# Optimization experiments

Hardware: AMD Instinct MI355X
Metric: run time of the kernel (lower is better)

## Reference

```python
import math
import jax
import jax.numpy as jnp
from jax import lax

D_MODEL = 1024
BATCH = 16
SEQ = 4096
DEPTH = 1
DEC_BATCH = 16
DEC_SEQ = 2048

N_META = 16
D_FF = 2816
EPS = 1e-6
H_A = 8
DH_A = 64
DV_A = 2 * DH_A
Q_BLOCK = 128
N_BUCKETS = 32
MAX_DISTANCE = 128
H_R = 16
N_R = 64
C_R = H_R * N_R
R_W = 64
R_A = 64
R_G = 128
LNX_EPS = 64e-5
ATT_QK = H_A * 2 * DH_A
ATT_V = H_A * DV_A
ATT_COLS = 2 * ATT_QK + ATT_V
RW_SIZES = (C_R, C_R, C_R, R_W, R_W, R_A, R_A, R_G)
RW_COLS = sum(RW_SIZES)
GATE_COLS = 2 * D_MODEL
N_IN = ATT_COLS + RW_COLS + GATE_COLS


def _split(x, sizes):
    cuts, acc = [], 0
    for s in sizes[:-1]:
        acc += s
        cuts.append(acc)
    return jnp.split(x, cuts, axis=-1)


def _rmsnorm(x, g):
    xf = x.astype(jnp.float32)
    y = xf * lax.rsqrt(jnp.mean(xf * xf, axis=-1, keepdims=True) + EPS)
    return (y * g.astype(jnp.float32)).astype(x.dtype)


def _swiglu(x, w_gate, w_up, w_down):
    return (jax.nn.silu(x @ w_gate) * (x @ w_up)) @ w_down


def _rel_bucket(rel):
    nb = N_BUCKETS // 2
    max_exact = nb // 2
    n = jnp.abs(rel)
    nf = jnp.maximum(n, 1).astype(jnp.float32)
    large = max_exact + (jnp.log(nf / max_exact) / math.log(MAX_DISTANCE / max_exact) * (nb - max_exact)).astype(jnp.int32)
    large = jnp.minimum(large, nb - 1)
    return (rel > 0).astype(jnp.int32) * nb + jnp.where(n < max_exact, n, large)


def _diff_attention(q, k, v, lam, rel_bias):
    B, L = q.shape[0], q.shape[1]
    n_blk = -(-L // Q_BLOCK)
    Lp = n_blk * Q_BLOCK
    qb = jnp.pad(q, ((0, 0), (0, Lp - L), (0, 0), (0, 0), (0, 0)))
    qb = jnp.moveaxis(qb.reshape(B, n_blk, Q_BLOCK, H_A, 2, DH_A), 1, 0)
    k1, k2 = k[..., 0, :], k[..., 1, :]
    k_pos = jnp.arange(L, dtype=jnp.int32)
    scale = DH_A ** -0.5
    table = rel_bias.astype(jnp.float32)

    def block(args):
        q_blk, start = args
        q_pos = start + jnp.arange(Q_BLOCK, dtype=jnp.int32)
        bias = jnp.transpose(table[_rel_bucket(k_pos[None, :] - q_pos[:, None])], (2, 0, 1))
        s1 = jnp.einsum('bqhd,bkhd->bhqk', q_blk[..., 0, :], k1) * scale + bias
        s2 = jnp.einsum('bqhd,bkhd->bhqk', q_blk[..., 1, :], k2) * scale + bias
        p = jax.nn.softmax(s1, axis=-1) - lam * jax.nn.softmax(s2, axis=-1)
        return jnp.einsum('bhqk,bkhd->bqhd', p, v)

    starts = jnp.arange(n_blk, dtype=jnp.int32) * Q_BLOCK
    out = lax.map(block, (qb, starts))
    return jnp.moveaxis(out, 0, 1).reshape(B, Lp, H_A, DV_A)[:, :L]


def _diff_attn_branch(p, l, P):
    B, L = p.shape[0], p.shape[1]
    q, k, v = _split(p.astype(jnp.float32), (ATT_QK, ATT_QK, ATT_V))
    q = q.reshape(B, L, H_A, 2, DH_A)
    k = k.reshape(B, L, H_A, 2, DH_A)
    v = v.reshape(B, L, H_A, DV_A)
    lam_init = 0.8 - 0.6 * math.exp(-0.3 * l)
    lam = (jnp.exp(jnp.sum(P['attn_lambda_q1'][l].astype(jnp.float32) * P['attn_lambda_k1'][l]))
           - jnp.exp(jnp.sum(P['attn_lambda_q2'][l].astype(jnp.float32) * P['attn_lambda_k2'][l])) + lam_init)
    o = _diff_attention(q, k, v, lam, P['rel_bias'])
    o = _rmsnorm(o, P['attn_subln'][l]) * (1.0 - lam_init)
    return o.reshape(B, L, ATT_V) @ P['w_attn_branch'][l]


def _centred_shift_mix(p, mu_prev, mu_next):
    prev = jnp.pad(p, ((0, 0), (1, 0), (0, 0)))[:, :-1]
    nxt = jnp.pad(p, ((0, 0), (0, 1), (0, 0)))[:, 1:]
    return p + mu_prev * (prev - p) + mu_next * (nxt - p)


def _wkv7_scan(r, w, k, v, a, b, reverse):
    def step(S, inp):
        r_t, w_t, k_t, v_t, a_t, b_t = inp
        sa = jnp.einsum('bhvk,bhk->bhv', S, a_t)
        S = S * w_t[:, :, None, :] + sa[..., None] * b_t[:, :, None, :] + v_t[..., None] * k_t[:, :, None, :]
        return S, jnp.einsum('bhvk,bhk->bhv', S, r_t)

    xs = tuple(jnp.moveaxis(t, 1, 0) for t in (r, w, k, v, a, b))
    S0 = jnp.zeros((r.shape[0], H_R, N_R, N_R), jnp.float32)
    _, ys = lax.scan(step, S0, xs, reverse=reverse)
    return jnp.moveaxis(ys, 0, 1)


def _rwkv7_direction(rh, vh, k, kk, wd, ad, w0, w2, a0, a2, k_a, r_k, reverse):
    B, L = k.shape[0], k.shape[1]
    logw = -jax.nn.softplus(-(w0 + jnp.tanh(wd) @ w2)) - 0.5
    decay = jnp.exp(-jnp.exp(logw)).reshape(B, L, H_R, N_R)
    a = jax.nn.sigmoid(a0 + ad @ a2)
    kd = (k * (1.0 + (a - 1.0) * k_a)).reshape(B, L, H_R, N_R)
    ah = a.reshape(B, L, H_R, N_R)
    y = _wkv7_scan(rh, decay, kd, vh, -kk, kk * ah, reverse)
    bonus = jnp.sum(rh * kd * r_k, axis=-1, keepdims=True) * vh
    return y, bonus


def _rwkv7_branch(p, l, P):
    B, L = p.shape[0], p.shape[1]
    p = _centred_shift_mix(p.astype(jnp.float32), P['rw_mu_prev'][l], P['rw_mu_next'][l])
    r, k, v, wd_f, wd_b, ad_f, ad_b, gd = _split(p, RW_SIZES)
    g = jax.nn.sigmoid(gd) @ P['rw_g2'][l]
    kk = (k * P['rw_k_k'][l]).reshape(B, L, H_R, N_R)
    kk = kk / jnp.maximum(jnp.sqrt(jnp.sum(kk * kk, axis=-1, keepdims=True)), 1e-12)
    rh = r.reshape(B, L, H_R, N_R)
    vh = v.reshape(B, L, H_R, N_R)
    y_f, bonus_f = _rwkv7_direction(rh, vh, k, kk, wd_f, ad_f, P['rw_w0'][l, 0], P['rw_w2'][l, 0],
                                    P['rw_a0'][l, 0], P['rw_a2'][l, 0], P['rw_k_a'][l], P['rw_r_k'][l], False)
    y_b, bonus_b = _rwkv7_direction(rh, vh, k, kk, wd_b, ad_b, P['rw_w0'][l, 1], P['rw_w2'][l, 1],
                                    P['rw_a0'][l, 1], P['rw_a2'][l, 1], P['rw_k_a'][l], P['rw_r_k'][l], True)
    y = y_f + y_b
    mu = jnp.mean(y, axis=-1, keepdims=True)
    var = jnp.mean(jnp.square(y - mu), axis=-1, keepdims=True)
    y = ((y - mu) * lax.rsqrt(var + LNX_EPS)).reshape(B, L, C_R) * P['rw_lnx_w'][l] + P['rw_lnx_b'][l]
    y = y + (bonus_f + bonus_b).reshape(B, L, C_R)
    return (y * g) @ P['w_rw_branch'][l]


def _layer(x, l, P):
    dt = x.dtype
    h = x + (0.5 * _swiglu(_rmsnorm(x, P['ffn1_norm'][l]), P['ffn1_w_gate'][l], P['ffn1_w_up'][l], P['ffn1_w_down'][l])).astype(dt)
    u = _rmsnorm(h, P['mix_norm'][l])
    p_att, p_rw, p_gate = _split(u @ P['w_in'][l], (ATT_COLS, RW_COLS, GATE_COLS))
    y_att = _diff_attn_branch(p_att, l, P)
    y_rw = _rwkv7_branch(p_rw, l, P)
    g_att, g_rw = jnp.split(jax.nn.sigmoid(p_gate.astype(jnp.float32)), 2, axis=-1)
    merged = g_att * y_att + g_rw * y_rw
    h = h + (merged @ P['w_out'][l]).astype(dt)
    h = h + (0.5 * _swiglu(_rmsnorm(h, P['ffn2_norm'][l]), P['ffn2_w_gate'][l], P['ffn2_w_up'][l], P['ffn2_w_down'][l])).astype(dt)
    return h


def _encode(x, P):
    B = x.shape[0]
    meta = jnp.broadcast_to(P['meta_tokens'].astype(x.dtype)[None], (B, N_META, D_MODEL))
    h = jnp.concatenate([meta, x], axis=1)
    for l in range(DEPTH):
        h = _layer(h, l, P)
    return _rmsnorm(h, P['final_norm'])[:, N_META:]


def setup_inputs(seed: int = 0) -> dict:
    key = jax.random.key(seed)
    ks = iter(jax.random.split(key, 48))
    f32 = jnp.float32

    def nrm(shape, scale):
        return jax.random.normal(next(ks), shape, f32) * scale

    def gain(shape):
        return 1.0 + nrm(shape, 0.02)

    def unif(shape, lo, hi):
        return jax.random.uniform(next(ks), shape, f32, lo, hi)

    return {
        'x_prompt': nrm((BATCH, SEQ, D_MODEL), 1.0),
        'x_sample': nrm((DEC_BATCH, DEC_SEQ, D_MODEL), 1.0),
        'meta_tokens': nrm((N_META, D_MODEL), 1.0),
        'rel_bias': nrm((N_BUCKETS, H_A), 0.5),
        'ffn1_norm': gain((DEPTH, D_MODEL)),
        'ffn1_w_gate': nrm((DEPTH, D_MODEL, D_FF), D_MODEL ** -0.5),
        'ffn1_w_up': nrm((DEPTH, D_MODEL, D_FF), D_MODEL ** -0.5),
        'ffn1_w_down': nrm((DEPTH, D_FF, D_MODEL), D_FF ** -0.5),
        'mix_norm': gain((DEPTH, D_MODEL)),
        'w_in': nrm((DEPTH, D_MODEL, N_IN), D_MODEL ** -0.5),
        'attn_lambda_q1': nrm((DEPTH, DH_A), 0.1),
        'attn_lambda_k1': nrm((DEPTH, DH_A), 0.1),
        'attn_lambda_q2': nrm((DEPTH, DH_A), 0.1),
        'attn_lambda_k2': nrm((DEPTH, DH_A), 0.1),
        'attn_subln': gain((DEPTH, DV_A)),
        'w_attn_branch': nrm((DEPTH, ATT_V, D_MODEL), ATT_V ** -0.5),
        'rw_mu_prev': unif((DEPTH, RW_COLS), 0.0, 0.5),
        'rw_mu_next': unif((DEPTH, RW_COLS), 0.0, 0.5),
        'rw_w0': unif((DEPTH, 2, C_R), -6.0, -1.0),
        'rw_w2': nrm((DEPTH, 2, R_W, C_R), 0.5 * R_W ** -0.5),
        'rw_a0': nrm((DEPTH, 2, C_R), 0.5),
        'rw_a2': nrm((DEPTH, 2, R_A, C_R), 0.5 * R_A ** -0.5),
        'rw_g2': nrm((DEPTH, R_G, C_R), R_G ** -0.5),
        'rw_k_k': 0.85 + nrm((DEPTH, C_R), 0.02),
        'rw_k_a': gain((DEPTH, C_R)),
        'rw_r_k': nrm((DEPTH, H_R, N_R), 0.1),
        'rw_lnx_w': gain((DEPTH, C_R)),
        'rw_lnx_b': nrm((DEPTH, C_R), 0.02),
        'w_rw_branch': nrm((DEPTH, C_R, D_MODEL), C_R ** -0.5),
# ... rest of the reference not shown
```

## Files before the change

### kernel.hip

```cpp
#include <hip/hip_runtime.h>
#include <hip/hip_cooperative_groups.h>
#include <stdint.h>
#include <string.h>
#include <stdio.h>
namespace cg = cooperative_groups;

typedef unsigned short u16;
typedef short bf16x8 __attribute__((ext_vector_type(8)));
typedef float f32x16 __attribute__((ext_vector_type(16)));
typedef float f32x4 __attribute__((ext_vector_type(4)));
typedef float f32x2 __attribute__((ext_vector_type(2)));
typedef unsigned u32x4 __attribute__((ext_vector_type(4)));
typedef unsigned u32x2 __attribute__((ext_vector_type(2)));
typedef __bf16 bf16x2_t __attribute__((ext_vector_type(2)));
typedef _Float16 f16x2_t __attribute__((ext_vector_type(2)));

#define NIN 8576
#define FFD 2816
#define EPSN 1e-6f
#define LOG2E 1.4426950408889634f
#define NGROUPS 6
#define PH_PER_G 13
#define NMETA_PH 4
#define NPHASES (1 + NMETA_PH + NGROUPS * PH_PER_G)
// ... 87 lines not shown
    for (int i = 0; i < 8; ++i) w[i] = pk_bf16(tile[(kk + 2 * i) * 65 + n], tile[(kk + 2 * i + 1) * 65 + n]);
    const int ng = n0 + n;
    const int row = mode == 0 ? ng : ((ng >> 5) * 64 + (ng & 31) + (mode == 2 ? 32 : 0));
    u32x4* d = (u32x4*)(dst + (size_t)row * K + k0 + kk);
    d[0] = (u32x4){w[0], w[1], w[2], w[3]};
    d[1] = (u32x4){w[4], w[5], w[6], w[7]};
    __syncthreads();
  }
}

__device__ void phase_prep(CP& p, char* lds) {
  if (blockIdx.x == 0) {
    const int tid = ltid();
    for (int idx = tid; idx < 8 * 511; idx += 256) {
      const int hd = idx / 511, di = idx - hd * 511, d = di - 255;
      const int n = d < 0 ? -d : d;
      int bk;
      if (n < 8) bk = n;
      else {
        const float nf = (float)n;
        int large = 8 + (int)(logf(nf / 8.0f) / 2.772588722239781f * 8.0f);
        bk = large < 15 ? large : 15;
      }
      const int bucket = (d > 0 ? 16 : 0) + bk;
      p.lut[hd * 512 + di] = p.rel_bias[bucket * 8 + hd] * LOG2E;
    }
    if (tid == 0) {
      float s1 = 0.f, s2 = 0.f;
      for (int i = 0; i < 64; ++i) { s1 += p.lq1[i] * p.lk1[i]; s2 += p.lq2[i] * p.lk2[i]; }
      p.lam[0] = expf(s1) - expf(s2) + 0.2f;
    }
  }
  prep_transpose(p.ffn1_wg, 1024, FFD, p.W1A, p.ffn1_norm, 1, lds);
  prep_transpose(p.ffn1_wu, 1024, FFD, p.W1A, p.ffn1_norm, 2, lds);
  prep_transpose(p.ffn1_wd, FFD, 1024, p.WD1, nullptr, 0, lds);
  prep_transpose(p.w_in, 1024, NIN, p.WIN, p.mix_norm, 0, lds);
  prep_transpose(p.w_attn, 1024, 1024, p.WATT, nullptr, 0, lds);
  prep_transpose(p.w_rw, 1024, 1024, p.WRW, nullptr, 0, lds);
  prep_transpose(p.w_out, 1024, 1024, p.WOUT, nullptr, 0, lds);
  prep_transpose(p.ffn2_wg, 1024, FFD, p.W2A, p.ffn2_norm, 1, lds);
  prep_transpose(p.ffn2_wu, 1024, FFD, p.W2A, p.ffn2_norm, 2, lds);
  prep_transpose(p.ffn2_wd, FFD, 1024, p.WD2, nullptr, 0, lds);
  prep_transpose(p.rw_w2, 64, 1024, p.W2F, nullptr, 0, lds);
  prep_transpose(p.rw_w2 + 64 * 1024, 64, 1024, p.W2B, nullptr, 0, lds);
  prep_transpose(p.rw_a2, 64, 1024, p.A2F, nullptr, 0, lds);
  prep_transpose(p.rw_a2 + 64 * 1024, 64, 1024, p.A2B, nullptr, 0, lds);
  prep_transpose(p.rw_g2, 128, 1024, p.G2T, nullptr, 0, lds);
}

__device__ void phase_rows(CP& p, const Grp& G) {
  const int lane = ltid() & 63;
  const int nw = gridDim.x * 4;
  const int gw = blockIdx.x * 4 + (ltid() >> 6);
  for (int row = gw; row < G.Mx; row += nw) {
    const float* src = G.x + (size_t)row * 1024;
    float ss = 0.f;
#pragma unroll
    for (int i = 0; i < 4; ++i) {
      const f32x4 v = *(const f32x4*)(src + i * 256 + lane * 4);
      ss += v.x * v.x + v.y * v.y + v.z * v.z + v.w * v.w;
      u32x2 o = {pk_bf16(v.x, v.y), pk_bf16(v.z, v.w)};
      *(u32x2*)(p.HB + (size_t)row * 1024 + i * 256 + lane * 4) = o;
    }
    ss = wave_sum(ss);
    if (lane == 0) { p.ss0[row] = ss; p.ss1[row] = 0.f; p.ss2[row] = 0.f; p.ss3[row] = 0.f; }
  }
  if (G.meta) return;
  const int Lp = (G.L + 31) & ~31;
  for (int r = gw; r < G.nseq * 16; r += nw) {
    const int s = r >> 4, t = r & 15;
    const u16* srcp = p.PM + (size_t)t * NIN;
    u16* dstp = p.P + (size_t)(G.Mx + r) * NIN;
    for (int c = lane * 8; c < NIN; c += 512)
      if (c < 2048 || c >= 3072) *(u32x4*)(dstp + c) = *(const u32x4*)(srcp + c);
    const int pos = (t & ~12) | ((t & 4) << 1) | ((t & 8) >> 1);
    for (int c = lane; c < 1024; c += 64) p.VT[(size_t)(s * 1024 + c) * Lp + pos] = srcp[2048 + c];
  }
}

#define LAS __attribute__((address_space(3)))
#define XB_TMO      128
#define XB_XCNT(j)  (256  + 64 * (j))
#define XB_XSUB(j)  (1280 + 64 * (j))
#define XB_XGEN(j)  (2304 + 64 * (j))
#define XB_TOP      3328
#define XB_TOPGEN   3392
#define XCD_BAR_WORDS 3456
#define XB_SPIN_CAP (1u << 18)
__device__ __forceinline__ unsigned xb_ld(unsigned* p) { return __hip_atomic_load(p, __ATOMIC_RELAXED, __HIP_MEMORY_SCOPE_AGENT); }
__device__ __forceinline__ unsigned xb_add(unsigned* p, unsigned v) { return __hip_atomic_fetch_add(p, v, __ATOMIC_RELAXED, __HIP_MEMORY_SCOPE_AGENT); }
__device__ __forceinline__ unsigned xb_xcc_id() { return (unsigned)__builtin_amdgcn_s_getreg((3 << 11) | 20) & 0xFu; }
#define XB_SPIN(cond, bar) do { unsigned _sp = 0; while (cond) { __builtin_amdgcn_s_sleep(1); \
    if ((++_sp & 255u) == 0u) { if (xb_ld(&(bar)[XB_TMO])) break; if (_sp > XB_SPIN_CAP) { atomicAdd(&(bar)[XB_TMO], 1u); break; } } } } while (0)
struct XcdBarrier { unsigned* bar; unsigned x; volatile LAS unsigned* st; };
__device__ __forceinline__ XcdBarrier xcd_barrier_post(unsigned* bar, volatile LAS unsigned* st) {
  XcdBarrier b; b.bar = bar; b.x = xb_xcc_id(); b.st = st;
  if (threadIdx.x == 0) (void)xb_add(&bar[XB_XCNT(b.x)], 1u);
  return b;
}
__device__ __forceinline__ void xcd_barrier_complete(unsigned* bar, unsigned x, unsigned& nloc, unsigned& nx) {
  const unsigned G = gridDim.x * gridDim.y * gridDim.z;
  unsigned sum, cnt, mine, sp = 0u;
  for (;;) {
    sum = 0u; cnt = 0u; mine = 0u;
#pragma unroll
    for (unsigned j = 0; j < 16; ++j) { const unsigned c = xb_ld(&bar[XB_XCNT(j)]); sum += c; cnt += (c > 0u) ? 1u : 0u; mine = (j == x) ? c : mine; }
    if (sum == G) break;
    __builtin_amdgcn_s_sleep(1);
    if ((++sp & 255u) == 0u) { if (xb_ld(&bar[XB_TMO])) break; if (sp > XB_SPIN_CAP) { atomicAdd(&bar[XB_TMO], 1u); break; } }
  }
  nloc = mine > 0u ? mine : 1u; nx = cnt > 0u ? cnt : 1u;
}
__device__ __forceinline__ void xcd_barrier(const XcdBarrier& b) {
  asm volatile("s_waitcnt vmcnt(0)" ::: "memory");
  __syncthreads();
  if (threadIdx.x == 0) {
    unsigned* bar = b.bar;
    __builtin_amdgcn_s_waitcnt(0);
    unsigned nloc = b.st[0], nx = b.st[1];
    if (nloc == 0u) { xcd_barrier_complete(bar, b.x, nloc, nx); b.st[0] = nloc; b.st[1] = nx; }
    const unsigned old = xb_add(&bar[XB_XSUB(b.x)], 1u);
// ... 296 lines not shown
#pragma unroll
      for (int i = 0; i < 4; ++i) {
        float o[4];
#pragma unroll
        for (int j = 0; j < 4; ++j) {
          const float g = acc[0][tb][4 * i + j] * rs, u = acc[1][tb][4 * i + j] * rs;
          o[j] = g * sigm(g) * u;
        }
        *(u32x2*)(dst + 8 * i) = (u32x2){pk_bf16(o[0], o[1]), pk_bf16(o[2], o[3])};
      }
    }
  }
}

template <int MODE>
__device__ __forceinline__ void epi_resid(const f32x16 (&acc)[2][2], int nbase, int tbase, CP& p, const Grp& G) {
  const int lane = ltid() & 63, l32 = lane & 31, h = lane >> 5;
  const float scale = MODE == 1 ? 1.f : 0.5f;
  float* ssout = MODE == 0 ? p.ss1 : (MODE == 1 ? p.ss2 : p.ss3);
#pragma unroll
  for (int tb = 0; tb < 2; ++tb) {
    const int tok = tbase + tb * 32 + l32;
    const bool valid = tok < G.Mx;
    float sq = 0.f;
    if (valid) {
      float* hp = p.H + (size_t)tok * 1024;
      u16* hb = p.HB + (size_t)tok * 1024;
      const float* rp = G.x + (size_t)tok * 1024;
#pragma unroll
      for (int nb = 0; nb < 2; ++nb)
#pragma unroll
        for (int i = 0; i < 4; ++i) {
          const int n = nbase + nb * 32 + 8 * i + 4 * h;
          f32x4 r;
          if (MODE == 0) r = *(const f32x4*)(rp + n);
          else { const u32x2 rb = *(const u32x2*)(hb + n); r = (f32x4){bf_lo(rb.x), bf_hi(rb.x), bf_lo(rb.y), bf_hi(rb.y)}; }
          f32x4 v;
          v.x = r.x + scale * acc[nb][tb][4 * i + 0];
          v.y = r.y + scale * acc[nb][tb][4 * i + 1];
          v.z = r.z + scale * acc[nb][tb][4 * i + 2];
          v.w = r.w + scale * acc[nb][tb][4 * i + 3];
          sq += v.x * v.x + v.y * v.y + v.z * v.z + v.w * v.w;
          if (MODE == 2) *(f32x4*)(hp + n) = v;
          else *(u32x2*)(hb + n) = (u32x2){pk_bf16(v.x, v.y), pk_bf16(v.z, v.w)};
        }
    }
    sq += __shfl_xor(sq, 32);
    if (valid && h == 0) atomicAdd(ssout + tok, sq);
  }
}

__device__ void phase_mix(CP& p, const Grp& G) {
  const int total = G.M * 432;
  for (int idx = blockIdx.x * 256 + ltid(); idx < total; idx += gridDim.x * 256) {
    const int row = idx / 432, ch = idx - row * 432;
    int s, t;
    if (row < G.Mx) { s = row >> G.lgS; t = 16 + (row & (G.S - 1)); } else { s = (row - G.Mx) >> 4; t = (row - G.Mx) & 15; }
    const int col = ch * 8;
    const u16* pc = p.P + (size_t)row * NIN + 3072 + col;
    const u32x4 c = *(const u32x4*)pc;
    u32x4 pv = {0, 0, 0, 0}, nx = {0, 0, 0, 0};
    if (t > 0) pv = *(const u32x4*)(p.P + (size_t)rowof(G, s, t - 1) * NIN + 3072 + col);
    if (t < G.L - 1) nx = *(const u32x4*)(p.P + (size_t)rowof(G, s, t + 1) * NIN + 3072 + col);
    const f32x4 mp0 = *(const f32x4*)(p.mu_prev + col), mp1 = *(const f32x4*)(p.mu_prev + col + 4);
    const f32x4 mn0 = *(const f32x4*)(p.mu_next + col), mn1 = *(const f32x4*)(p.mu_next + col + 4);
    float o[8];
#pragma unroll
    for (int e = 0; e < 4; ++e) {
      const float c0 = bf_lo(c[e]), c1 = bf_hi(c[e]);
      const float mpa = e < 2 ? mp0[2 * e] : mp1[2 * e - 4], mpb = e < 2 ? mp0[2 * e + 1] : mp1[2 * e - 3];
      const float mna = e < 2 ? mn0[2 * e] : mn1[2 * e - 4], mnb = e < 2 ? mn0[2 * e + 1] : mn1[2 * e - 3];
      o[2 * e] = c0 + mpa * (bf_lo(pv[e]) - c0) + mna * (bf_lo(nx[e]) - c0);
      o[2 * e + 1] = c1 + mpb * (bf_hi(pv[e]) - c1) + mnb * (bf_hi(nx[e]) - c1);
    }
    if (col < 3072) {
      const int sec = col >> 10, ci = col & 1023, head = ci >> 6, c0 = ci & 63;
      const size_t ro = ((size_t)row * 16 + head) * 192 + sec * 64 + c0;
      const u32x4 pk = (u32x4){pk_f16(o[0], o[1]), pk_f16(o[2], o[3]), pk_f16(o[4], o[5]), pk_f16(o[6], o[7])};
      *(u32x4*)(p.RKV + ro) = pk;
      if (sec == 1) { *(u32x4*)(p.DIR0 + ro) = pk; *(u32x4*)(p.DIR1 + ro) = pk; }
    } else {
      const int fc = col - 3072;
      if (fc < 128) {
#pragma unroll
        for (int e = 0; e < 8; ++e) o[e] = 1.f - 2.f / (1.f + __expf(2.f * o[e]));
      } else if (fc >= 256) {
#pragma unroll
        for (int e = 0; e < 8; ++e) o[e] = sigm(o[e]);
      }
      *(u32x4*)(p.F + (size_t)row * 384 + fc) = (u32x4){pk_bf16(o[0], o[1]), pk_bf16(o[2], o[3]), pk_bf16(o[4], o[5]), pk_bf16(o[6], o[7])};
    }
  }
}

__device__ __forceinline__ void epi_decay(const f32x16 (&acc)[2][2], int nbase, int tbase, int M, const float* w0, u16* DIR) {
  const int lane = ltid() & 63, l32 = lane & 31, h = lane >> 5;
  const int head = nbase >> 6;
#pragma unroll
  for (int tb = 0; tb < 2; ++tb) {
    const int tok = tbase + tb * 32 + l32;
    if (tok < M) {
      u16* dst = DIR + ((size_t)tok * 16 + head) * 192;
#pragma unroll
      for (int nb = 0; nb < 2; ++nb)
#pragma unroll
        for (int i = 0; i < 4; ++i) {
// ... 111 lines not shown
  __builtin_amdgcn_s_setprio(3);
  for (int c = 0; c < nch; ++c) {
    if (c + 1 < nch) issue(c + 1);
    const float* b = buf + (c & 1) * 6144;
#pragma unroll 1
    for (int g0 = 0; g0 < 16; g0 += LPR) {
      float ykeep = 0.f;
#pragma unroll 2
      for (int j = 0; j < LPR; ++j) {
        const int st = g0 + j;
        const float* q = b + st * 384 + kc * KPL;
        f32x4 kk[KPL / 4], rr[KPL / 4], ww[KPL / 4], dd[KPL / 4], bb[KPL / 4];
#pragma unroll
        for (int jj = 0; jj < KPL / 4; ++jj) {
          kk[jj] = *(const f32x4*)(q + 4 * jj);
          rr[jj] = *(const f32x4*)(q + 64 + 4 * jj);
          ww[jj] = *(const f32x4*)(q + 128 + 4 * jj);
          dd[jj] = *(const f32x4*)(q + 192 + 4 * jj);
          bb[jj] = *(const f32x4*)(q + 256 + 4 * jj);
        }
        const float vv = b[st * 384 + 320 + row];
        float sa0 = 0.f, sa1 = 0.f;
#pragma unroll
        for (int jj = 0; jj < KPL / 4; ++jj) {
          sa0 += S[4 * jj] * kk[jj][0]; sa1 += S[4 * jj + 1] * kk[jj][1];
          sa0 += S[4 * jj + 2] * kk[jj][2]; sa1 += S[4 * jj + 3] * kk[jj][3];
        }
        float sa = sa0 + sa1;
        sa = LPR == 8 ? reduce8(sa) : reduce4(sa);
        float y0 = 0.f, y1 = 0.f;
#pragma unroll
        for (int jj = 0; jj < KPL / 4; ++jj)
#pragma unroll
          for (int e = 0; e < 4; ++e) {
            const float sn = S[4 * jj + e] * ww[jj][e] + (sa * bb[jj][e] + vv * dd[jj][e]);
            S[4 * jj + e] = sn;
            if (e & 1) y1 += sn * rr[jj][e]; else y0 += sn * rr[jj][e];
          }
        float y = y0 + y1;
        y = LPR == 8 ? reduce8(y) : reduce4(y);
        ykeep = (kc == j) ? y : ykeep;
      }
      const int n = c * 16 + g0 + kc, t = dir ? L - 1 - n : n;
      Y[(size_t)rowof(G, s, t) * 1024 + head * 64 + row] = bf16_1(ykeep);
    }
    if (c + 1 < nch) commit((c + 1) & 1);
    __syncthreads();
  }
  __builtin_amdgcn_s_setprio(0);
}

__device__ void attn_tile(CP& p, const Grp& G, int s, int hd, int qb, char* lds, float lam) {
  const int tid = ltid(), lane = tid & 63, wave = tid >> 6, l32 = lane & 31, h = lane >> 5;
  const int L = G.L, Lp = (G.L + 31) & ~31;
  const u16* Pb = p.P;
  float* lutl = (float*)(lds + 61440);
  __syncthreads();
  for (int i = tid; i < 511; i += 256) lutl[i] = p.lut[hd * 512 + i];
  const int q = 16 + qb * 128 + wave * 32 + l32;
  const int qc = s * G.S + (q - 16);
  const int qw0 = 16 + qb * 128 + wave * 32;
  u16* odst = p.O + (size_t)qc * 1024 + hd * 128;
  const int kkey = tid >> 3, kch = (tid & 7) ^ ((kkey >> 1) & 7);
  const u16* vsrc[2];
#pragma unroll
  for (int i = 0; i < 2; ++i) {
    const int c = tid + 256 * i, dv = c >> 2, c4 = (c & 3) ^ ((dv >> 2) & 3);
    vsrc[i] = p.VT + ((size_t)(s * 1024 + hd * 128 + dv) * Lp) + c4 * 8;
  }
  const unsigned lds0 = __builtin_amdgcn_readfirstlane((unsigned)(uintptr_t)(LAS char*)lds + wave * 1024);
  const int ntile = (L + 31) >> 5;
#pragma unroll 1
  for (int br = 0; br < 2; ++br) {
    bf16x8 qv[4];
#pragma unroll
    for (int ks = 0; ks < 4; ++ks) {
      const u32x4 raw = *(const u32x4*)(Pb + (size_t)qc * NIN + hd * 128 + br * 64 + ks * 16 + h * 8);
      u32x4 sc;
#pragma unroll
      for (int e = 0; e < 4; ++e) sc[e] = pk_bf16(bf_lo(raw[e]) * 0.125f, bf_hi(raw[e]) * 0.125f);
      qv[ks] = __builtin_bit_cast(bf16x8, sc);
    }
    const u16* kp = Pb + 1024 + hd * 128 + br * 64 + kch * 8;
    auto stage = [&](int kt) {
      const int kt0 = kt * 32;
      const unsigned sb = lds0 + (kt % 5) * 12288;
      int kr = kt0 + kkey; kr = kr < L ? kr : L - 1;
      glds16(kp + (size_t)rowof(G, s, kr) * NIN, sb);
      glds16(vsrc[0] + kt0, sb + 4096);
      glds16(vsrc[1] + kt0, sb + 8192);
    };
    f32x16 O[4];
#pragma unroll
    for (int mb = 0; mb < 4; ++mb)
#pragma unroll
      for (int r = 0; r < 16; ++r) O[mb][r] = 0.f;
    float mrun = -1e30f, lrun = 0.f;
    asm volatile("s_waitcnt vmcnt(0) lgkmcnt(0)" ::: "memory");
    __builtin_amdgcn_s_barrier();
#pragma unroll
    for (int s0 = 0; s0 < 4; ++s0)
      if (s0 < ntile) stage(s0);
    const float cneg = lutl[0], cpos = lutl[510];
    for (int kt = 0; kt < ntile; ++kt) {
      const int kt0 = kt * 32;
      {
        const int rem = ntile - 1 - kt;
        if (rem >= 3) asm volatile("s_waitcnt vmcnt(9)" ::: "memory");
        else if (rem == 2) asm volatile("s_waitcnt vmcnt(6)" ::: "memory");
        else if (rem == 1) asm volatile("s_waitcnt vmcnt(3)" ::: "memory");
        else asm volatile("s_waitcnt vmcnt(0)" ::: "memory");
      }
      __builtin_amdgcn_s_barrier();
      if (kt + 4 < ntile) stage(kt + 4);
      const char* st = lds + (kt % 5) * 12288;
      f32x16 sacc;
#pragma unroll
      for (int r = 0; r < 16; ++r) sacc[r] = 0.f;
      bf16x8 kf[4], vf[4][2];
#pragma unroll
      for (int ks = 0; ks < 4; ++ks) kf[ks] = *(const bf16x8*)(st + l32 * 128 + (((ks * 2 + h) ^ ((l32 >> 1) & 7)) << 4));
#pragma unroll
      for (int mb = 0; mb < 4; ++mb)
#pragma unroll
        for (int s2 = 0; s2 < 2; ++s2) {
          const int vr = mb * 32 + l32;
          vf[mb][s2] = *(const bf16x8*)(st + 4096 + vr * 64 + (((2 * s2 + h) ^ ((vr >> 2) & 3)) << 4));
        }
      __builtin_amdgcn_sched_barrier(0);
#pragma unroll
      for (int ks = 0; ks < 4; ++ks) sacc = __builtin_amdgcn_mfma_f32_32x32x16_bf16(kf[ks], qv[ks], sacc, 0, 0, 0);
      const bool farneg = (kt0 + 31) <= (qw0 - 128);
      const bool farpos = kt0 >= (qw0 + 31 + 128);
      float ps = 0.f, alpha;
      if ((farneg || farpos) && (kt0 + 32 <= L)) {
        const float cv = farneg ? cneg : cpos;
        float mx = fmaxf(fmaxf(sacc[0], sacc[1]), sacc[2]);
#pragma unroll
        for (int r = 3; r < 15; r += 2) mx = fmaxf(fmaxf(mx, sacc[r]), sacc[r + 1]);
        mx = fmaxf(mx, sacc[15]);
        mx = fmaxf(mx, __shfl_xor(mx, 32));
        const float mnew = fmaxf(mrun, mx * LOG2E + cv);
        alpha = __builtin_amdgcn_exp2f(mrun - mnew);
        mrun = mnew;
        const float sh = cv - mnew;
#pragma unroll
        for (int r = 0; r < 16; ++r) { sacc[r] = __builtin_amdgcn_exp2f(sacc[r] * LOG2E + sh); ps += sacc[r]; }
      } else {
        float mx = -1e30f;
        if (farneg || farpos) {
          const float cv = farneg ? cneg : cpos;
#pragma unroll
          for (int r = 0; r < 16; ++r) { sacc[r] = sacc[r] * LOG2E + cv; }
        } else {
#pragma unroll
          for (int r = 0; r < 16; ++r) {
            const int key = kt0 + 8 * (r >> 2) + 4 * h + (r & 3);
            int d = key - q + 255;
            d = d < 0 ? 0 : (d > 510 ? 510 : d);
            sacc[r] = sacc[r] * LOG2E + lutl[d];
          }
        }
        if (kt0 + 32 > L) {
#pragma unroll
          for (int r = 0; r < 16; ++r) {
            const int key = kt0 + 8 * (r >> 2) + 4 * h + (r & 3);
            if (key >= L) sacc[r] = -INFINITY;
          }
        }
#pragma unroll
        for (int r = 0; r < 16; ++r) mx = fmaxf(mx, sacc[r]);
        mx = fmaxf(mx, __shfl_xor(mx, 32));
        const float mnew = fmaxf(mrun, mx);
        alpha = __builtin_amdgcn_exp2f(mrun - mnew);
        mrun = mnew;
#pragma unroll
        for (int r = 0; r < 16; ++r) { sacc[r] = __builtin_amdgcn_exp2f(sacc[r] - mnew); ps += sacc[r]; }
      }
      lrun = lrun * alpha + ps;
      if (__any(alpha != 1.f)) {
#pragma unroll
        for (int mb = 0; mb < 4; ++mb)
#pragma unroll
          for (int r = 0; r < 16; ++r) O[mb][r] *= alpha;
      }
      bf16x8 pf[2];
#pragma unroll
      for (int s2 = 0; s2 < 2; ++s2) {
        u32x4 w;
#pragma unroll
        for (int e = 0; e < 4; ++e) w[e] = pk_bf16(sacc[8 * s2 + 2 * e], sacc[8 * s2 + 2 * e + 1]);
        pf[s2] = __builtin_bit_cast(bf16x8, w);
      }
      __builtin_amdgcn_sched_barrier(0);
#pragma unroll
      for (int s2 = 0; s2 < 2; ++s2)
#pragma unroll
        for (int mb = 0; mb < 4; ++mb)
          O[mb] = __builtin_amdgcn_mfma_f32_32x32x16_bf16(vf[mb][s2], pf[s2], O[mb], 0, 0, 0);
    }
    const float lt = lrun + __shfl_xor(lrun, 32);
    if (br == 0) {
      const float i1 = 1.f / lt;
#pragma unroll
      for (int mb = 0; mb < 4; ++mb)
#pragma unroll
        for (int i = 0; i < 4; ++i)
          if (q < L) *(u32x2*)(odst + mb * 32 + 8 * i + 4 * h) = (u32x2){pk_bf16(O[mb][4 * i] * i1, O[mb][4 * i + 1] * i1), pk_bf16(O[mb][4 * i + 2] * i1, O[mb][4 * i + 3] * i1)};
    } else {
      const float i2 = lam / lt;
      float ssq = 0.f;
#pragma unroll
      for (int mb = 0; mb < 4; ++mb)
#pragma unroll
        for (int i = 0; i < 4; ++i) {
          u32x2 w = {0, 0};
          if (q < L) w = *(const u32x2*)(odst + mb * 32 + 8 * i + 4 * h);
          const float o0 = bf_lo(w.x) - O[mb][4 * i] * i2, o1v = bf_hi(w.x) - O[mb][4 * i + 1] * i2, o2 = bf_lo(w.y) - O[mb][4 * i + 2] * i2, o3 = bf_hi(w.y) - O[mb][4 * i + 3] * i2;
          O[mb][4 * i] = o0; O[mb][4 * i + 1] = o1v; O[mb][4 * i + 2] = o2; O[mb][4 * i + 3] = o3;
          ssq += o0 * o0 + o1v * o1v + o2 * o2 + o3 * o3;
        }
      ssq += __shfl_xor(ssq, 32);
      const float rn = rsqrtf(ssq * (1.f / 128.f) + EPSN) * 0.8f;
      if (q < L) {
#pragma unroll
        for (int mb = 0; mb < 4; ++mb)
#pragma unroll
          for (int i = 0; i < 4; ++i) {
            const int dv = mb * 32 + 8 * i + 4 * h;
            const f32x4 g = *(const f32x4*)(p.subln + dv);
            *(u32x2*)(odst + dv) = (u32x2){pk_bf16(O[mb][4 * i] * rn * g.x, O[mb][4 * i + 1] * rn * g.y),
                                           pk_bf16(O[mb][4 * i + 2] * rn * g.z, O[mb][4 * i + 3] * rn * g.w)};
          }
      }
    }
  }
}

__device__ void phase_mixer(CP& p, const Grp& G, int g, char* lds) {
  if (G.nseq == 4) { for (int t = blockIdx.x; t < 256; t += gridDim.x) scan_task<8>(p, G, t, lds); }
  else { for (int t = blockIdx.x; t < 256; t += gridDim.x) scan_task<4>(p, G, t, lds); }
  const int nqb = G.S >> 7;
  const int natt = G.nseq * 8 * nqb;
  const float lam = p.lam[0];
  int* shw = (int*)(lds + 65536 - 16);
  while (true) {
    __syncthreads();
    if (ltid() == 0) *shw = atomicAdd(p.cnt + g, 1);
    __syncthreads();
    const int t = *shw;
    if (t >= natt) break;
    const int qb = t % nqb, r = t / nqb, hd = r & 7, s = r >> 3;
// ... 12 lines not shown
      const u32x4 b0 = *(const u32x4*)(p.Y1 + (size_t)row * 1024 + c0), b1 = *(const u32x4*)(p.Y1 + (size_t)row * 1024 + c0 + 8);
#pragma unroll
      for (int e = 0; e < 4; ++e) {
        y[2 * e] = bf_lo(a0[e]) + bf_lo(b0[e]); y[2 * e + 1] = bf_hi(a0[e]) + bf_hi(b0[e]);
        y[8 + 2 * e] = bf_lo(a1[e]) + bf_lo(b1[e]); y[8 + 2 * e + 1] = bf_hi(a1[e]) + bf_hi(b1[e]);
      }
    }
    float s1 = 0.f;
#pragma unroll
    for (int e = 0; e < 16; ++e) s1 += y[e];
    s1 = reduce4(s1);
    const float mu = s1 * (1.f / 64.f);
    float s2 = 0.f;
#pragma unroll
    for (int e = 0; e < 16; ++e) { const float d = y[e] - mu; s2 += d * d; }
    s2 = reduce4(s2);
    const float rstd = rsqrtf(s2 * (1.f / 64.f) + 64e-5f);
    const size_t rec = ((size_t)row * 16 + head) * 192 + hc;
    float rr[16], vv[16], kd[16];
    {
      const u32x4 r0 = *(const u32x4*)(p.RKV + rec), r1 = *(const u32x4*)(p.RKV + rec + 8);
      const u32x4 v0 = *(const u32x4*)(p.RKV + rec + 128), v1 = *(const u32x4*)(p.RKV + rec + 136);
      const u32x4 f0 = *(const u32x4*)(p.DIR0 + rec + 64), f1 = *(const u32x4*)(p.DIR0 + rec + 72);
      const u32x4 g0 = *(const u32x4*)(p.DIR1 + rec + 64), g1 = *(const u32x4*)(p.DIR1 + rec + 72);
#pragma unroll
      for (int e = 0; e < 4; ++e) {
        rr[2 * e] = h_lo(r0[e]); rr[2 * e + 1] = h_hi(r0[e]); rr[8 + 2 * e] = h_lo(r1[e]); rr[8 + 2 * e + 1] = h_hi(r1[e]);
        vv[2 * e] = h_lo(v0[e]); vv[2 * e + 1] = h_hi(v0[e]); vv[8 + 2 * e] = h_lo(v1[e]); vv[8 + 2 * e + 1] = h_hi(v1[e]);
        kd[2 * e] = h_lo(f0[e]) + h_lo(g0[e]); kd[2 * e + 1] = h_hi(f0[e]) + h_hi(g0[e]);
        kd[8 + 2 * e] = h_lo(f1[e]) + h_lo(g1[e]); kd[8 + 2 * e + 1] = h_hi(f1[e]) + h_hi(g1[e]);
      }
    }
    float bs = 0.f;
#pragma unroll
    for (int e = 0; e < 16; ++e) bs += rr[e] * kd[e] * p.r_k[c0 + e];
    bs = reduce4(bs);
    const u32x4 g0 = *(const u32x4*)(p.G + (size_t)row * 1024 + c0), g1 = *(const u32x4*)(p.G + (size_t)row * 1024 + c0 + 8);
    float o[16];
#pragma unroll
    for (int e = 0; e < 16; ++e) {
      const unsigned gw = e < 8 ? g0[e >> 1] : g1[(e - 8) >> 1];
      const float gg = (e & 1) ? bf_hi(gw) : bf_lo(gw);
      o[e] = ((y[e] - mu) * rstd * p.lnx_w[c0 + e] + p.lnx_b[c0 + e] + bs * vv[e]) * gg;
    }
    u16* dst = (u16*)p.H + (size_t)row * 1024 + c0;
    *(u32x4*)dst = (u32x4){pk_bf16(o[0], o[1]), pk_bf16(o[2], o[3]), pk_bf16(o[4], o[5]), pk_bf16(o[6], o[7])};
    *(u32x4*)(dst + 8) = (u32x4){pk_bf16(o[8], o[9]), pk_bf16(o[10], o[11]), pk_bf16(o[12], o[13]), pk_bf16(o[14], o[15])};
  }
}

__device__ void phase_final(CP& p, const Grp& G) {
  const int lane = ltid() & 63;
  const int nw = gridDim.x * 4;
  for (int row = blockIdx.x * 4 + (ltid() >> 6); row < G.Mx; row += nw) {
    const float rs = rsqrtf(p.ss3[row] * (1.f / 1024.f) + EPSN);
    const float* hp = p.H + (size_t)row * 1024;
    float* op = G.out + (size_t)row * 1024;
#pragma unroll
    for (int i = 0; i < 4; ++i) {
      const f32x4 v = *(const f32x4*)(hp + i * 256 + lane * 4);
      const f32x4 g = *(const f32x4*)(p.final_norm + i * 256 + lane * 4);
      *(f32x4*)(op + i * 256 + lane * 4) = (f32x4){v.x * rs * g.x, v.y * rs * g.y, v.z * rs * g.z, v.w * rs * g.w};
    }
  }
}

__device__ void run_phase(CP& p, int ph, char* lds) {
  int* gctr = p.cnt + 64 + ph * 64;
  if (ph == 0) { phase_prep(p, lds); return; }
  int g, k;
  if (ph <= NMETA_PH) { g = -1; k = ph - 1; }
  else { g = (ph - 1 - NMETA_PH) / PH_PER_G; k = (ph - 1 - NMETA_PH) - g * PH_PER_G; }
  const Grp G = get_grp(p, g);
  const int Mall = G.M;
  const int M = G.Mx;
  u16* Pout = G.meta ? p.PM : p.P;
  switch (k) {
    case 0: phase_rows(p, G); break;
    case 1:
      gemm_phase_w(p.HB, 1024, M, p.W1A, 1024, 2 * FFD, lds, gctr, [&](const f32x16 (&acc)[2][2], int nb, int tb) { epi_swiglu(acc, nb, tb, M, p.ss0, p.ACT); });
      break;
    case 2:
      gemm_phase_w(p.ACT, FFD, M, p.WD1, FFD, 1024, lds, gctr, [&](const f32x16 (&acc)[2][2], int nb, int tb) { epi_resid<0>(acc, nb, tb, p, G); });
      break;
    case 3:
      gemm_phase_w(p.HB, 1024, M, p.WIN, 1024, NIN, lds, gctr, [&](const f32x16 (&acc)[2][2], int nbase, int tbase) {
        const int lane = ltid() & 63, l32 = lane & 31, h = lane >> 5;
#pragma unroll
        for (int tb = 0; tb < 2; ++tb) {
          const int tok = tbase + tb * 32 + l32;
          if (tok < M) {
            const float rs = rsqrtf(p.ss1[tok] * (1.f / 1024.f) + EPSN);
            if (!G.meta && nbase >= 2048 && nbase < 3072) {
              const int s = tok >> G.lgS, t = 16 + (tok & (G.S - 1));
              const int Lp = (G.L + 31) & ~31;
              const int pos = (t & ~12) | ((t & 4) << 1) | ((t & 8) >> 1);
              u16* vt = p.VT + ((size_t)(s * 1024 + (nbase - 2048)) * Lp) + pos;
#pragma unroll
              for (int nb = 0; nb < 2; ++nb)
#pragma unroll
                for (int r = 0; r < 16; ++r) {
                  const int dvl = nb * 32 + 8 * (r >> 2) + 4 * h + (r & 3);
                  vt[(size_t)dvl * Lp] = bf16_1(acc[nb][tb][r] * rs);
                }
            } else {
              u16* dst = Pout + (size_t)tok * NIN + nbase + 4 * h;
#pragma unroll
              for (int nb = 0; nb < 2; ++nb)
#pragma unroll
                for (int i = 0; i < 4; ++i)
                  *(u32x2*)(dst + nb * 32 + 8 * i) = (u32x2){pk_bf16(acc[nb][tb][4 * i] * rs, acc[nb][tb][4 * i + 1] * rs),
                                                             pk_bf16(acc[nb][tb][4 * i + 2] * rs, acc[nb][tb][4 * i + 3] * rs)};
            }
          }
        }
      });
      break;
    case 4: phase_mix(p, G); break;
    case 5:
      gemm_phase(p.F, 384, Mall, p.W2F, 64, 1024, lds, gctr, [&](const f32x16 (&acc)[2][2], int nb, int tb) { epi_decay(acc, nb, tb, Mall, p.rw_w0, p.DIR0); });
      gemm_phase(p.F + 64, 384, Mall, p.W2B, 64, 1024, lds, gctr + 8, [&](const f32x16 (&acc)[2][2], int nb, int tb) { epi_decay(acc, nb, tb, Mall, p.rw_w0 + 1024, p.DIR1); });
      gemm_phase(p.F + 128, 384, Mall, p.A2F, 64, 1024, lds, gctr + 16, [&](const f32x16 (&acc)[2][2], int nb, int tb) { epi_adir(acc, nb, tb, Mall, p, 0); });
      gemm_phase(p.F + 192, 384, Mall, p.A2B, 64, 1024, lds, gctr + 24, [&](const f32x16 (&acc)[2][2], int nb, int tb) { epi_adir(acc, nb, tb, Mall, p, 1); });
      gemm_phase(p.F + 256, 384, Mall, p.G2T, 128, 1024, lds, gctr + 32, [&](const f32x16 (&acc)[2][2], int nbase, int tbase) {
        const int lane = ltid() & 63, l32 = lane & 31, h = lane >> 5;
#pragma unroll
        for (int tb = 0; tb < 2; ++tb) {
          const int tok = tbase + tb * 32 + l32;
          if (tok < Mall) {
            u16* dst = p.G + (size_t)tok * 1024 + nbase + 4 * h;
#pragma unroll
            for (int nb = 0; nb < 2; ++nb)
#pragma unroll
              for (int i = 0; i < 4; ++i)
                *(u32x2*)(dst + nb * 32 + 8 * i) = (u32x2){pk_bf16(acc[nb][tb][4 * i], acc[nb][tb][4 * i + 1]), pk_bf16(acc[nb][tb][4 * i + 2], acc[nb][tb][4 * i + 3])};
          }
        }
      });
      break;
    case 6: phase_mixer(p, G, g, lds); break;
    case 7: phase_post(p, G); break;
    case 8: {
      const int nN = 8, nM = (M + 255) >> 8, nt = nN * nM;
      const int wave = ltid() >> 6;
      const int lane = ltid() & 63, l32 = lane & 31, h = lane >> 5;
      const int xcd = blockIdx.x & 7, g8 = gridDim.x >> 3;
      const int tq = nt >> 3, trm = nt & 7;
      const int tstart = xcd < trm ? xcd * (tq + 1) : trm * (tq + 1) + (xcd - trm) * tq;
// ... 66 lines not shown
  if (threadIdx.x == 0) xb_words = make_uint4(0u, 0u, 0u, 0u);
  __syncthreads();
  const XcdBarrier xb = xcd_barrier_post(pp->bar, (volatile LAS unsigned*)&xb_words);
  for (int ph = ph_lo; ph < ph_hi; ++ph) {
    run_phase(*pp, ph, lds);
    if (coop && ph + 1 < ph_hi) {
      if (ph == 0) cg::this_grid().sync();
      else xcd_barrier(xb);
    }
  }
}

extern "C" void kernel_launch(void* const* d_in, const int* in_sizes, int n_in, void* d_out, int out_size, void* d_ws,
                              size_t ws_size, hipStream_t stream) {
  Params p;
  memset(&p, 0, sizeof(p));
  const float** f = (const float**)&p;
  for (int i = 0; i < 35; ++i) f[i] = (const float*)d_in[i];
  p.out = (float*)d_out;
  char* w = (char*)d_ws;
  size_t off = 0;
  auto alloc = [&](size_t bytes) { char* r = w + off; off += (bytes + 255) & ~(size_t)255; return r; };
  p.W1A = (u16*)alloc((size_t)2 * FFD * 1024 * 2);
  p.WD1 = (u16*)alloc((size_t)1024 * FFD * 2);
  p.WIN = (u16*)alloc((size_t)NIN * 1024 * 2);
  p.WATT = (u16*)alloc((size_t)1024 * 1024 * 2);
  p.WRW = (u16*)alloc((size_t)1024 * 1024 * 2);
  p.WOUT = (u16*)alloc((size_t)1024 * 1024 * 2);
  p.W2A = (u16*)alloc((size_t)2 * FFD * 1024 * 2);
  p.WD2 = (u16*)alloc((size_t)1024 * FFD * 2);
  p.W2F = (u16*)alloc((size_t)1024 * 64 * 2);
  p.W2B = (u16*)alloc((size_t)1024 * 64 * 2);
  p.A2F = (u16*)alloc((size_t)1024 * 64 * 2);
  p.A2B = (u16*)alloc((size_t)1024 * 64 * 2);
  p.G2T = (u16*)alloc((size_t)1024 * 128 * 2);
  p.lut = (float*)alloc(8 * 512 * 4);
  p.cnt = (int*)alloc((64 + NPHASES * 64) * 4);
  p.lam = (float*)alloc(256);
  p.bar = (unsigned*)alloc(XCD_BAR_WORDS * 4);
  const size_t R = MAXROWS;
  p.H = (float*)alloc(R * 1024 * 4);
  p.HB = (u16*)alloc(R * 1024 * 2);
  p.ACT = (u16*)alloc(R * FFD * 2);
  p.Y0 = p.ACT;
  p.Y1 = p.ACT + R * 1024;
  p.F = p.ACT + R * 2048;
  p.P = (u16*)alloc(R * NIN * 2);
  p.RKV = (u16*)alloc(R * 16 * 192 * 2);
  p.DIR0 = (u16*)alloc(R * 16 * 192 * 2);
  p.DIR1 = (u16*)alloc(R * 16 * 192 * 2);
  p.G = (u16*)alloc(R * 1024 * 2);
  p.O = (u16*)alloc(R * 1024 * 2);
  p.MERGED = (u16*)alloc(R * 1024 * 2);
  p.VT = (u16*)alloc((size_t)8 * 8 * 128 * 2080 * 2);
  p.PM = (u16*)alloc((size_t)16 * NIN * 2);
  p.ss0 = (float*)alloc(R * 4);
  p.ss1 = (float*)alloc(R * 4);
  p.ss2 = (float*)alloc(R * 4);
  p.ss3 = (float*)alloc(R * 4);
  if (off > ws_size) { fprintf(stderr, "workspace too small: need %zu have %zu\n", off, ws_size); return; }
  static int grid_blocks = 0;
  if (!grid_blocks) {
    int dev = 0, cus = 0, per_cu = 0;
    hipGetDevice(&dev);
    hipDeviceGetAttribute(&cus, hipDeviceAttributeMultiprocessorCount, dev);
    hipOccupancyMaxActiveBlocksPerMultiprocessor(&per_cu, mega, 256, 0);
    per_cu = 2;
    grid_blocks = cus * per_cu;
  }
  hipMemsetAsync(p.bar, 0, XCD_BAR_WORDS * 4, stream);
  hipMemsetAsync(p.cnt, 0, (64 + NPHASES * 64) * 4, stream);
  int ph_lo = 0, ph_hi = NPHASES, coop = 1;
  void* args[] = {&p, &ph_lo, &ph_hi, &coop};
  hipError_t e = hipLaunchCooperativeKernel((void*)mega, dim3(grid_blocks), dim3(256), args, 0, stream);
  if (e != hipSuccess) fprintf(stderr, "cooperative launch failed: %s (grid %d)\n", hipGetErrorString(e), grid_blocks);
}
```

Baseline: 17.65 ms.

## Stage 64-key attention tiles with double buffering instead of 5-deep 32-key ring

The attention inner loop now loads 64 keys per stage into a two-slot LDS buffer, replacing the five-slot ring of 32-key tiles with a four-tile prefetch. Each 64-key tile is processed as two 32-key halves. The transposed V layout is padded to multiples of 64 with a new swizzle, and the buffer allocation grows to match. This cuts the number of barriers and wait points per key, but the prefetch distance drops to one stage and waits become full vmcnt(0). Unroll-2 pragmas are also added to a few row loops.

New measurement: 17.55 ms. No clear change (-0.6%).

```diff
diff --git a/kernel.hip b/kernel.hip
--- a/kernel.hip
+++ b/kernel.hip
@@ -163,6 +163,7 @@
   const int lane = ltid() & 63;
   const int nw = gridDim.x * 4;
   const int gw = blockIdx.x * 4 + (ltid() >> 6);
+#pragma unroll 2
   for (int row = gw; row < G.Mx; row += nw) {
     const float* src = G.x + (size_t)row * 1024;
     float ss = 0.f;
@@ -177,7 +178,7 @@
     if (lane == 0) { p.ss0[row] = ss; p.ss1[row] = 0.f; p.ss2[row] = 0.f; p.ss3[row] = 0.f; }
   }
   if (G.meta) return;
-  const int Lp = (G.L + 31) & ~31;
+  const int Lp = (G.L + 63) & ~63;
   for (int r = gw; r < G.nseq * 16; r += nw) {
     const int s = r >> 4, t = r & 15;
     const u16* srcp = p.PM + (size_t)t * NIN;
@@ -580,6 +581,7 @@
 
 __device__ void phase_mix(CP& p, const Grp& G) {
   const int total = G.M * 432;
+#pragma unroll 2
   for (int idx = blockIdx.x * 256 + ltid(); idx < total; idx += gridDim.x * 256) {
     const int row = idx / 432, ch = idx - row * 432;
     int s, t;
@@ -797,24 +799,26 @@
 
 __device__ void attn_tile(CP& p, const Grp& G, int s, int hd, int qb, char* lds, float lam) {
   const int tid = ltid(), lane = tid & 63, wave = tid >> 6, l32 = lane & 31, h = lane >> 5;
-  const int L = G.L, Lp = (G.L + 31) & ~31;
+  const int L = G.L, Lp = (G.L + 63) & ~63;
   const u16* Pb = p.P;
-  float* lutl = (float*)(lds + 61440);
+  float* lutl = (float*)(lds + 49152);
   __syncthreads();
   for (int i = tid; i < 511; i += 256) lutl[i] = p.lut[hd * 512 + i];
   const int q = 16 + qb * 128 + wave * 32 + l32;
   const int qc = s * G.S + (q - 16);
   const int qw0 = 16 + qb * 128 + wave * 32;
   u16* odst = p.O + (size_t)qc * 1024 + hd * 128;
-  const int kkey = tid >> 3, kch = (tid & 7) ^ ((kkey >> 1) & 7);
-  const u16* vsrc[2];
-#pragma unroll
-  for (int i = 0; i < 2; ++i) {
-    const int c = tid + 256 * i, dv = c >> 2, c4 = (c & 3) ^ ((dv >> 2) & 3);
-    vsrc[i] = p.VT + ((size_t)(s * 1024 + hd * 128 + dv) * Lp) + c4 * 8;
+  int kkey[2], kchn[2];
+#pragma unroll
+  for (int i = 0; i < 2; ++i) { const int c = tid + 256 * i; kkey[i] = c >> 3; kchn[i] = (c & 7) ^ ((kkey[i] >> 1) & 7); }
+  const u16* vsrc[4];
+#pragma unroll
+  for (int i = 0; i < 4; ++i) {
+    const int c = tid + 256 * i, dv = c >> 3, c8 = (c & 7) ^ ((dv >> 1) & 7);
+    vsrc[i] = p.VT + ((size_t)(s * 1024 + hd * 128 + dv) * Lp) + c8 * 8;
   }
   const unsigned lds0 = __builtin_amdgcn_readfirstlane((unsigned)(uintptr_t)(LAS char*)lds + wave * 1024);
-  const int ntile = (L + 31) >> 5;
+  const int n64 = (L + 63) >> 6;
 #pragma unroll 1
   for (int br = 0; br < 2; ++br) {
     bf16x8 qv[4];
@@ -826,14 +830,17 @@
       for (int e = 0; e < 4; ++e) sc[e] = pk_bf16(bf_lo(raw[e]) * 0.125f, bf_hi(raw[e]) * 0.125f);
       qv[ks] = __builtin_bit_cast(bf16x8, sc);
     }
-    const u16* kp = Pb + 1024 + hd * 128 + br * 64 + kch * 8;
+    const u16* kp = Pb + 1024 + hd * 128 + br * 64;
     auto stage = [&](int kt) {
-      const int kt0 = kt * 32;
-      const unsigned sb = lds0 + (kt % 5) * 12288;
-      int kr = kt0 + kkey; kr = kr < L ? kr : L - 1;
-      glds16(kp + (size_t)rowof(G, s, kr) * NIN, sb);
-      glds16(vsrc[0] + kt0, sb + 4096);
-      glds16(vsrc[1] + kt0, sb + 8192);
+      const int k0 = kt * 64;
+      const unsigned sb = lds0 + (kt & 1) * 24576;
+#pragma unroll
+      for (int i = 0; i < 2; ++i) {
+        int kr = k0 + kkey[i]; kr = kr < L ? kr : L - 1;
+        glds16(kp + (size_t)rowof(G, s, kr) * NIN + kchn[i] * 8, sb + i * 4096);
+      }
+#pragma unroll
+      for (int i = 0; i < 4; ++i) glds16(vsrc[i] + k0, sb + 8192 + i * 4096);
     };
     f32x16 O[4];
 #pragma unroll
@@ -843,22 +850,18 @@
     float mrun = -1e30f, lrun = 0.f;
     asm volatile("s_waitcnt vmcnt(0) lgkmcnt(0)" ::: "memory");
     __builtin_amdgcn_s_barrier();
-#pragma unroll
-    for (int s0 = 0; s0 < 4; ++s0)
-      if (s0 < ntile) stage(s0);
+    stage(0);
     const float cneg = lutl[0], cpos = lutl[510];
-    for (int kt = 0; kt < ntile; ++kt) {
-      const int kt0 = kt * 32;
-      {
-        const int rem = ntile - 1 - kt;
-        if (rem >= 3) asm volatile("s_waitcnt vmcnt(9)" ::: "memory");
-        else if (rem == 2) asm volatile("s_waitcnt vmcnt(6)" ::: "memory");
-        else if (rem == 1) asm volatile("s_waitcnt vmcnt(3)" ::: "memory");
-        else asm volatile("s_waitcnt vmcnt(0)" ::: "memory");
-      }
+    for (int kt = 0; kt < n64; ++kt) {
+      asm volatile("s_waitcnt vmcnt(0)" ::: "memory");
       __builtin_amdgcn_s_barrier();
-      if (kt + 4 < ntile) stage(kt + 4);
-      const char* st = lds + (kt % 5) * 12288;
+      if (kt + 1 < n64) stage(kt + 1);
+      const char* st64 = lds + (kt & 1) * 24576;
+#pragma unroll 1
+      for (int hf = 0; hf < 2; ++hf) {
+      const int kt0 = kt * 64 + hf * 32;
+      if (kt0 >= L) break;
+      const char* st = st64 + hf * 4096;
       f32x16 sacc;
 #pragma unroll
       for (int r = 0; r < 16; ++r) sacc[r] = 0.f;
@@ -870,7 +873,7 @@
 #pragma unroll
         for (int s2 = 0; s2 < 2; ++s2) {
           const int vr = mb * 32 + l32;
-          vf[mb][s2] = *(const bf16x8*)(st + 4096 + vr * 64 + (((2 * s2 + h) ^ ((vr >> 2) & 3)) << 4));
+          vf[mb][s2] = *(const bf16x8*)(st64 + 8192 + vr * 128 + (((hf * 4 + 2 * s2 + h) ^ ((vr >> 1) & 7)) << 4));
         }
       __builtin_amdgcn_sched_barrier(0);
 #pragma unroll
@@ -943,6 +946,7 @@
 #pragma unroll
         for (int mb = 0; mb < 4; ++mb)
           O[mb] = __builtin_amdgcn_mfma_f32_32x32x16_bf16(vf[mb][s2], pf[s2], O[mb], 0, 0, 0);
+      }
     }
     const float lt = lrun + __shfl_xor(lrun, 32);
     if (br == 0) {
@@ -1061,6 +1065,7 @@
 __device__ void phase_final(CP& p, const Grp& G) {
   const int lane = ltid() & 63;
   const int nw = gridDim.x * 4;
+#pragma unroll 2
   for (int row = blockIdx.x * 4 + (ltid() >> 6); row < G.Mx; row += nw) {
     const float rs = rsqrtf(p.ss3[row] * (1.f / 1024.f) + EPSN);
     const float* hp = p.H + (size_t)row * 1024;
@@ -1102,7 +1107,7 @@
             const float rs = rsqrtf(p.ss1[tok] * (1.f / 1024.f) + EPSN);
             if (!G.meta && nbase >= 2048 && nbase < 3072) {
               const int s = tok >> G.lgS, t = 16 + (tok & (G.S - 1));
-              const int Lp = (G.L + 31) & ~31;
+              const int Lp = (G.L + 63) & ~63;
               const int pos = (t & ~12) | ((t & 4) << 1) | ((t & 8) >> 1);
               u16* vt = p.VT + ((size_t)(s * 1024 + (nbase - 2048)) * Lp) + pos;
 #pragma unroll
@@ -1275,7 +1280,7 @@
   p.G = (u16*)alloc(R * 1024 * 2);
   p.O = (u16*)alloc(R * 1024 * 2);
   p.MERGED = (u16*)alloc(R * 1024 * 2);
-  p.VT = (u16*)alloc((size_t)8 * 8 * 128 * 2080 * 2);
+  p.VT = (u16*)alloc((size_t)8 * 8 * 128 * 2112 * 2);
   p.PM = (u16*)alloc((size_t)16 * NIN * 2);
   p.ss0 = (float*)alloc(R * 4);
   p.ss1 = (float*)alloc(R * 4);
```
